# Optimization experiments

Measured on AMD Instinct MI355X. Metric: run time of the kernel, lower is better.

Reference implementation:

```python
import jax, jax.numpy as jnp
from jax import lax
import numpy as np

D_MODEL = 1024
BATCH = 16
SEQ = 256
DEPTH = 4
DEC_BATCH = 8
DEC_SEQ = 2048
PAST_LEN = 256

GRID_W = 64
N_EVEN = (DEPTH + 1) // 2
N_ODD = DEPTH // 2
D_FF = 4 * D_MODEL
EPS = 1e-6
ROPE_BASE = 10000.0
CHUNK = 64
Q_BLOCK = 128
H_A = 4
DK_A = 64
DV_A = 128
GATE_RANK = 16
GATE_NORM = 16.0
H_B = 4
DK_B = 64
DV_B = 128
H_C = 8
Q_LORA = 256
KV_LORA = 256
QK_NOPE = 128
QK_ROPE = 64
V_HEAD_C = 128
A_QK = H_A * DK_A
A_V = H_A * DV_A
B_QK = H_B * DK_B
B_V = H_B * DV_B
EVEN_SPLITS = (A_QK, A_QK, A_V, A_V, 2 * GATE_RANK, B_QK, B_QK, B_V, B_V)
EVEN_IN = 2 * A_QK + 2 * A_V + 2 * GATE_RANK + 2 * B_QK + 2 * B_V
EVEN_OUT = A_V + B_V
ODD_SPLITS = (Q_LORA, KV_LORA, QK_ROPE)
ODD_IN = Q_LORA + KV_LORA + QK_ROPE


def rms_norm(x, g=None):
    xf = x.astype(jnp.float32)
    y = xf * lax.rsqrt(jnp.mean(jnp.square(xf), axis=-1, keepdims=True) + EPS)
    if g is not None:
        y = y * g.astype(jnp.float32)
    return y.astype(x.dtype)


def split_cols(x, sizes):
    return jnp.split(x, np.cumsum(sizes)[:-1].tolist(), axis=-1)


def ada_mod(cond, w_ada, b_ada):
    m = jnp.einsum('bd,de->be', jax.nn.silu(cond), w_ada) + b_ada
    return jnp.split(m[:, None, :], 6, axis=-1)


def pre_norm_mod(x, g, shift, scale):
    return rms_norm(x, g) * (1.0 + scale) + shift


def post_norm_residual(x, y, g, gate):
    return x + gate * rms_norm(y, g)


def sq_relu_mlp(h, w1, w2):
    u = jax.nn.relu(jnp.einsum('bld,df->blf', h, w1))
    return jnp.einsum('blf,fd->bld', jnp.square(u), w2)


def axial_rope(rows, rot_dim):
    row = jnp.repeat(jnp.arange(rows), GRID_W).astype(jnp.float32)
    col = jnp.tile(jnp.arange(GRID_W), rows).astype(jnp.float32)
    n_freq = rot_dim // 4
    inv = ROPE_BASE ** (-jnp.arange(n_freq, dtype=jnp.float32) / n_freq)
    ang = jnp.concatenate([row[:, None] * inv, col[:, None] * inv], axis=-1)
    return jnp.cos(ang), jnp.sin(ang)


def apply_rope(x, cos, sin):
    half = x.shape[-1] // 2
    xf = x.astype(jnp.float32)
    x1, x2 = xf[..., :half], xf[..., half:]
    c, s = cos[None, :, None, :], sin[None, :, None, :]
    return jnp.concatenate([x1 * c - x2 * s, x1 * s + x2 * c], axis=-1).astype(x.dtype)


def chunked_gated_scan(q, k, v, log_a, s0):
    nb, L, H, _ = q.shape
    dv = v.shape[-1]
    n = L // CHUNK

    def to_chunks(t):
        t = t.astype(jnp.float32).reshape(nb, n, CHUNK, H, t.shape[-1])
        return jnp.transpose(t, (1, 0, 3, 2, 4))

    qc, kc, vc, gc = to_chunks(q), to_chunks(k), to_chunks(v), to_chunks(log_a)
    causal_in_chunk = jnp.tril(jnp.ones((CHUNK, CHUNK), dtype=bool))

    def step(S, inp):
        qi, ki, vi, gi = inp
        b = jnp.cumsum(gi, axis=2)
        b_last = b[:, :, -1:, :]
        q_dec = qi * jnp.exp(b)
        k_inv = ki * jnp.exp(-b)
        a = jnp.where(causal_in_chunk, jnp.einsum('bhik,bhjk->bhij', q_dec, k_inv), 0.0)
        o = jnp.einsum('bhik,bhkv->bhiv', q_dec, S) + jnp.einsum('bhij,bhjv->bhiv', a, vi)
        k_up = ki * jnp.exp(b_last - b)
        S_new = jnp.exp(b_last[:, :, 0, :])[..., None] * S + jnp.einsum('bhjk,bhjv->bhkv', k_up, vi)
        return S_new, o

    S_fin, oc = lax.scan(step, s0.astype(jnp.float32), (qc, kc, vc, gc))
    o = jnp.transpose(oc, (1, 0, 3, 2, 4)).reshape(nb, L, H, dv)
    return o.astype(q.dtype), S_fin


def bidir_scan(q, k, v, log_a_fwd, log_a_bwd, s_fwd, s_bwd):
    flip = lambda t: jnp.flip(t, axis=1)
    o_f, S_f = chunked_gated_scan(q, k, v, log_a_fwd, s_fwd)
    o_b, S_b = chunked_gated_scan(flip(q), flip(k), flip(v), flip(log_a_bwd), s_bwd)
    return o_f + flip(o_b), S_f, S_b


def even_mixer(h, w_in, w_gk2, b_gk2, gla_norm, ret_decay, w_out, s_gla, s_ret, rope):
    nb, L, _ = h.shape
    proj = jnp.einsum('bld,de->ble', h, w_in)
    qa, ka, va, ga, gk_lr, qb, kb, vb, gb = split_cols(proj, EVEN_SPLITS)
    qa = qa.reshape(nb, L, H_A, DK_A) * DK_A ** -0.5
    ka = ka.reshape(nb, L, H_A, DK_A)
    va = va.reshape(nb, L, H_A, DV_A)
    gate_pre = jnp.einsum('bldr,drk->bldk', gk_lr.reshape(nb, L, 2, GATE_RANK), w_gk2) + b_gk2
    log_a = (jax.nn.log_sigmoid(gate_pre.astype(jnp.float32)) / GATE_NORM).reshape(nb, L, 2, H_A, DK_A)
    o_a, sa_f, sa_b = bidir_scan(qa, ka, va, log_a[:, :, 0], log_a[:, :, 1], s_gla[:, 0], s_gla[:, 1])
    o_a = rms_norm(o_a, gla_norm).reshape(nb, L, A_V) * jax.nn.silu(ga)
    qb = qb.reshape(nb, L, H_B, DK_B)
    kb = kb.reshape(nb, L, H_B, DK_B) * DK_B ** -0.5
    vb = vb.reshape(nb, L, H_B, DV_B)
    if rope is not None:
        qb, kb = apply_rope(qb, *rope), apply_rope(kb, *rope)
    log_g = -jnp.exp(ret_decay.astype(jnp.float32))
    g_f = jnp.broadcast_to(log_g[0][:, None], (nb, L, H_B, DK_B))
    g_b = jnp.broadcast_to(log_g[1][:, None], (nb, L, H_B, DK_B))
    o_b, sb_f, sb_b = bidir_scan(qb, kb, vb, g_f, g_b, s_ret[:, 0], s_ret[:, 1])
    o_b = rms_norm(o_b).reshape(nb, L, B_V) * jax.nn.silu(gb)
    y = jnp.einsum('ble,ed->bld', jnp.concatenate([o_a, o_b], axis=-1), w_out)
    return y, jnp.stack([sa_f, sa_b], axis=1), jnp.stack([sb_f, sb_b], axis=1)


def blocked_attention(q, k, v):
    nb, Lq, H, dq = q.shape
    dv = v.shape[-1]
    scale = dq ** -0.5
    kf, vf = k.astype(jnp.float32), v.astype(jnp.float32)
    qblocks = jnp.moveaxis(q.reshape(nb, Lq // Q_BLOCK, Q_BLOCK, H, dq), 1, 0)

    def one_block(qi):
        s = jnp.einsum('bqhd,bkhd->bhqk', qi.astype(jnp.float32), kf) * scale
        p = jax.nn.softmax(s, axis=-1)
        return jnp.einsum('bhqk,bkhv->bqhv', p, vf).astype(q.dtype)

    out = lax.map(one_block, qblocks)
    return jnp.moveaxis(out, 0, 1).reshape(nb, Lq, H, dv)


def mla_expand(ckv, kpe, w_kv_b, rope):
    nb, L, _ = ckv.shape
    kv = jnp.einsum('blr,re->ble', ckv, w_kv_b).reshape(nb, L, H_C, QK_NOPE + V_HEAD_C)
    k_pe = kpe[:, :, None, :]
    if rope is not None:
        k_pe = apply_rope(k_pe, *rope)
    k = jnp.concatenate([kv[..., :QK_NOPE], jnp.broadcast_to(k_pe, (nb, L, H_C, QK_ROPE))], axis=-1)
    return k, kv[..., QK_NOPE:]


def mla_mixer(h, w_in, q_a_norm, w_q_b, kv_a_norm, w_kv_b, w_out, rope, ckv_ctx=None, kpe_ctx=None):
    nb, L, _ = h.shape
    q_lat, ckv, kpe = split_cols(jnp.einsum('bld,de->ble', h, w_in), ODD_SPLITS)
    q = jnp.einsum('blr,re->ble', rms_norm(q_lat, q_a_norm), w_q_b).reshape(nb, L, H_C, QK_NOPE + QK_ROPE)
    ckv = rms_norm(ckv, kv_a_norm)
    k, v = mla_expand(ckv, kpe, w_kv_b, rope)
    if rope is not None:
        q = jnp.concatenate([q[..., :QK_NOPE], apply_rope(q[..., QK_NOPE:], *rope)], axis=-1)
    if ckv_ctx is not None:
        k_c, v_c = mla_expand(ckv_ctx, kpe_ctx, w_kv_b, None)
        k = jnp.concatenate([k_c, k], axis=1)
        v = jnp.concatenate([v_c, v], axis=1)
    o = blocked_attention(q, k, v)
    y = jnp.einsum('ble,ed->bld', o.reshape(nb, L, H_C * V_HEAD_C), w_out)
    return y, ckv, kpe


def setup_inputs(seed: int = 0) -> dict:
    key = jax.random.key(seed)
    ks = iter(jax.random.split(key, 32))
    nrm = lambda shape, scale: jax.random.normal(next(ks), shape, jnp.float32) * scale
    gain = lambda shape: 1.0 + nrm(shape, 0.05)
    decay_init = jnp.log(-jnp.log1p(-(2.0 ** (-5.0 - jnp.arange(H_B, dtype=jnp.float32)))))
    return {
        'x_prompt': nrm((BATCH, SEQ, D_MODEL), 1.0),
        'x_sample': nrm((DEC_BATCH, DEC_SEQ, D_MODEL), 1.0),
        'cache_ckv': nrm((DEC_BATCH, N_ODD, PAST_LEN, KV_LORA), 1.0),
        'cache_kpe': nrm((DEC_BATCH, N_ODD, PAST_LEN, QK_ROPE), 1.0),
        'state_gla': nrm((DEC_BATCH, N_EVEN, 2, H_A, DK_A, DV_A), 1.0),
        'state_ret': nrm((DEC_BATCH, N_EVEN, 2, H_B, DK_B, DV_B), 1.0),
        'c': nrm((DEC_BATCH, D_MODEL), 1.0),
        'c_ctx': nrm((D_MODEL,), 1.0),
        'w_ada': nrm((DEPTH, D_MODEL, 6 * D_MODEL), 0.5 * D_MODEL ** -0.5),
        'b_ada': nrm((DEPTH, 6 * D_MODEL), 0.02),
        'norm_mix_pre': gain((DEPTH, D_MODEL)),
        'norm_mix_post': gain((DEPTH, D_MODEL)),
        'norm_mlp_pre': gain((DEPTH, D_MODEL)),
        'norm_mlp_post': gain((DEPTH, D_MODEL)),
        'w_in_even': nrm((N_EVEN, D_MODEL, EVEN_IN), D_MODEL ** -0.5),
        'w_gk2': nrm((N_EVEN, 2, GATE_RANK, A_QK), GATE_RANK ** -0.5),
        'b_gk2': nrm((N_EVEN, 2, A_QK), 0.1),
        'gla_norm': gain((N_EVEN, DV_A)),
        'ret_decay': decay_init + nrm((N_EVEN, 2, H_B), 0.05),
        'w_out_even': nrm((N_EVEN, EVEN_OUT, D_MODEL), EVEN_OUT ** -0.5),
        'w_in_odd': nrm((N_ODD, D_MODEL, ODD_IN), D_MODEL ** -0.5),
        'q_a_norm': gain((N_ODD, Q_LORA)),
        'w_q_b': nrm((N_ODD, Q_LORA, H_C * (QK_NOPE + QK_ROPE)), Q_LORA ** -0.5),
        'kv_a_norm': gain((N_ODD, KV_LORA)),
        'w_kv_b': nrm((N_ODD, KV_LORA, H_C * (QK_NOPE + V_HEAD_C)), KV_LORA ** -0.5),
        'w_out_odd': nrm((N_ODD, H_C * V_HEAD_C, D_MODEL), (H_C * V_HEAD_C) ** -0.5),
        'w_mlp1': nrm((DEPTH, D_MODEL, D_FF), D_MODEL ** -0.5),
        'w_mlp2': nrm((DEPTH, D_FF, D_MODEL), D_FF ** -0.5),
    }


def reference(x_prompt, x_sample, cache_ckv, cache_kpe, state_gla, state_ret, c, c_ctx,
              w_ada, b_ada, norm_mix_pre, norm_mix_post, norm_mlp_pre, norm_mlp_post,
              w_in_even, w_gk2, b_gk2, gla_norm, ret_decay, w_out_even,
              w_in_odd, q_a_norm, w_q_b, kv_a_norm, w_kv_b, w_out_odd,
              w_mlp1, w_mlp2):
    n_lat = x_sample.shape[1]
    rows = n_lat // GRID_W
    rope_ret = axial_rope(rows, DK_B)
    rope_mla = axial_rope(rows, QK_ROPE)
    nb_ctx = x_prompt.shape[0]
    zero_gla = jnp.zeros((nb_ctx, 2, H_A, DK_A, DV_A), jnp.float32)
    zero_ret = jnp.zeros((nb_ctx, 2, H_B, DK_B, DV_B), jnp.float32)

    xc, xl = x_prompt, x_sample
    new_ckv, new_kpe, new_gla, new_ret = [], [], [], []
    for l in range(DEPTH):
        i = l // 2
        sh1c, sc1c, gt1c, sh2c, sc2c, gt2c = ada_mod(c_ctx[None, :], w_ada[l], b_ada[l])
        sh1l, sc1l, gt1l, sh2l, sc2l, gt2l = ada_mod(c, w_ada[l], b_ada[l])
        hc = pre_norm_mod(xc, norm_mix_pre[l], sh1c, sc1c)
        hl = pre_norm_mod(xl, norm_mix_pre[l], sh1l, sc1l)
# ... rest of the reference not shown
```

## Files before the change

### kernel.hip

```cpp
#include <hip/hip_runtime.h>
#include <hip/hip_bf16.h>
#include <cstdio>
#include <cstdint>
namespace pg8 {
#define PG8_LAS __attribute__((address_space(3)))
typedef unsigned short bf16_t;
typedef short bf16x8 __attribute__((ext_vector_type(8)));
typedef float f32x4 __attribute__((ext_vector_type(4)));
typedef unsigned u32x4 __attribute__((ext_vector_type(4)));
constexpr int BM = 256, BK = 64, HALF = 128, HTB = HALF * BK * 2  , STAGE_BYTES = 8 * HTB, NXCD = 8, WGM = 8;

__host__ __device__ __forceinline__ int lds_byte(int r, int c) { const int st = (r >> 4) * 2 + (c >> 5), rr = r & 15, cc = c & 31, ob = rr * 64 + cc * 2; return st * 1024 + (ob ^ (((ob >> 9) & 1) << 5)); }
__host__ __device__ __forceinline__ void stage_rc(int b, int& R, int& C) { const int st = b / 1024, sb = b % 1024, swz = sb ^ (((sb >> 9) & 1) << 5); R = (st >> 1) * 16 + swz / 64; C = (st & 1) * 32 + (swz % 64) / 2; }
__host__ __device__ __forceinline__ int perm32(int rho) { const int n = rho >> 4, i = rho & 15; return 8 * (i >> 2) + 4 * n + (i & 3); }

struct Unit { int pm, pn, ks, kt0, nt; };
struct Gemm { const bf16_t* A; const bf16_t* Bt; int M, N, K; };

struct StaticOrder {
    int nM, nN, nwg, G, c, ntk;
    __host__ __device__ void init(int M, int N, int G_, int c_, int K) { nM = M / BM; nN = N / BM; nwg = nM * nN; G = G_; c = c_; ntk = K / BK; }
    __host__ __device__ bool next(int i, Unit& u) const { return map((long)i * G + c, u); }
    __host__ __device__ bool map(long L, Unit& u) const {
        if (L >= nwg) return false;
// ... 56 lines not shown
            for (int m = 0; m < 4; ++m) { bf16_t* rowp = O + (size_t)(row0 + ai * HALF + m * 16) * ldc + col0;
#pragma unroll
                for (int bj = 0; bj < 2; ++bj) { f32x4 v0 = acc[ai][bj][m][0], v1 = acc[ai][bj][m][1];
                    if (ACT == 1) {
#pragma unroll
                        for (int j = 0; j < 4; ++j) { const float a = fmaxf(v0[j], 0.f), b = fmaxf(v1[j], 0.f); v0[j] = a * a; v1[j] = b * b; } }
                    u32x4 w; w.x = cvt_pk_bf16(v0[0], v0[1]); w.y = cvt_pk_bf16(v0[2], v0[3]); w.z = cvt_pk_bf16(v1[0], v1[1]); w.w = cvt_pk_bf16(v1[2], v1[3]);
                    *(u32x4*)(rowp + bj * HALF) = w; } }
    }
};
struct EpiProj {
    static constexpr bool PERM = true, AFTER_DRAIN = false;
    bf16_t* O; int ldc;
    __device__ __forceinline__ void operator()(const f32x4 (&acc)[2][2][4][2], const Unit& u, int wr, int wc, int fr, int fq) const {
        const int row0 = u.pm * BM + wr * 64 + fr;
        if (u.pn < 12) {
            const int col0 = u.pn * BM + wc * 32 + 8 * fq;
#pragma unroll
            for (int ai = 0; ai < 2; ++ai)
#pragma unroll
                for (int m = 0; m < 4; ++m) { bf16_t* rowp = O + (size_t)(row0 + ai * HALF + m * 16) * ldc + col0;
#pragma unroll
                    for (int bj = 0; bj < 2; ++bj) { const f32x4 v0 = acc[ai][bj][m][0], v1 = acc[ai][bj][m][1];
                        u32x4 w; w.x = cvt_pk_bf16(v0[0], v0[1]); w.y = cvt_pk_bf16(v0[2], v0[3]); w.z = cvt_pk_bf16(v1[0], v1[1]); w.w = cvt_pk_bf16(v1[2], v1[3]);
                        *(u32x4*)(rowp + bj * HALF) = w; } }
        } else if (wc == 0) {
            const int col0 = 3072 + 32 * (u.ks < 0 ? 0 : u.ks) + 8 * fq;
#pragma unroll
            for (int ai = 0; ai < 2; ++ai)
#pragma unroll
                for (int m = 0; m < 4; ++m) { const f32x4 v0 = acc[ai][0][m][0], v1 = acc[ai][0][m][1];
                    u32x4 w; w.x = cvt_pk_bf16(v0[0], v0[1]); w.y = cvt_pk_bf16(v0[2], v0[3]); w.z = cvt_pk_bf16(v1[0], v1[1]); w.w = cvt_pk_bf16(v1[2], v1[3]);
                    *(u32x4*)(O + (size_t)(row0 + ai * HALF + m * 16) * ldc + col0) = w; }
        }
    }
};
struct EpiYsplit {
    static constexpr bool PERM = true, AFTER_DRAIN = false;
    bf16_t* Y; bf16_t* SL;
    __device__ __forceinline__ void operator()(const f32x4 (&acc)[2][2][4][2], const Unit& u, int wr, int wc, int fr, int fq) const {
        const int row0 = u.pm * BM + wr * 64 + fr; const int col0 = u.pn * BM + wc * 32 + 8 * fq;
        if (u.ks < 0) {
// ... 56 lines not shown
                                   if (grow < 4096) *(f32x4*)(out_ckv + ((size_t)((grow >> 8) * 2 + li) * 256 + (grow & 255)) * 256 + col) = v; } } }
        } else if (wc < 2) {
#pragma unroll
            for (int ai = 0; ai < 2; ++ai)
#pragma unroll
                for (int m = 0; m < 4; ++m) { const int r = ai * HALF + wr * 64 + m * 16 + fr; const int grow = u.pm * BM + r;
#pragma unroll
                    for (int n = 0; n < 2; ++n) { const int col = wc * 32 + n * 16 + 4 * fq; const f32x4 v = acc[ai][0][m][n];
                        *(f32x4*)(KPERAW + (size_t)grow * 64 + col) = v;
                        if (grow < 4096) *(f32x4*)(out_kpe + ((size_t)((grow >> 8) * 2 + li) * 256 + (grow & 255)) * 64 + col) = v; } }
        }
    }
};

template <class Epi, class Sched, bool ALIGN_EPI = false, bool SP2 = false>
__device__ __forceinline__ void gemm_phase(PG8_LAS unsigned char* lds, const Gemm g, const Sched& S, const Epi& E, const int tid) {
    const int  wid = __builtin_amdgcn_readfirstlane(tid >> 6), lane = tid & 63, wr = wid >> 2, wc = wid & 3, fr = lane & 15, fq = lane >> 4;
    const int K = g.K;
    unsigned voffA[2], voffB[2];
#pragma unroll
    for (int i = 0; i < 2; ++i) { int R, C; stage_rc(tid * 16 + i * 8192, R, C); const int Rb = Epi::PERM ? ((R & ~31) + perm32(R & 31)) : R;
        voffA[i] = (unsigned)(R * K + C) * 2u; voffB[i] = (unsigned)(Rb * K + C) * 2u; }
    const size_t kstep = (size_t)(BK * 2);
    const size_t hstep = (size_t)HALF * K * 2;
    const size_t tstep = 2 * hstep;
    const unsigned ldsw = (unsigned)wid * 1024u;
    const int aoff = lds_byte(wr * 64 + fr, fq * 8), boff = lds_byte(wc * 32 + fr, fq * 8);
#define PG8_SA(b, h) (((b) * 2 + (h)) * HTB)
#define PG8_SB(b, h) ((4 + (b) * 2 + (h)) * HTB)
#define PG8_STAGE(bufoff, gbase, voff) do { _Pragma("unroll") for (int _i = 0; _i < 2; ++_i) \
        __builtin_amdgcn_global_load_lds((const unsigned*)((const char*)(gbase) + (voff)[_i]), (PG8_LAS unsigned*)(lds + (bufoff) + ldsw + _i * 8192), 16, 0, 0); } while (0)
#define PG8_LDA(dst, b, h) do { _Pragma("unroll") for (int m = 0; m < 4; ++m) _Pragma("unroll") for (int k = 0; k < 2; ++k) dst[m][k] = *(const PG8_LAS bf16x8*)(lds + PG8_SA(b, h) + aoff + m * 2048 + k * 1024); } while (0)
#define PG8_LDB(dst, b, h) do { _Pragma("unroll") for (int n = 0; n < 2; ++n) _Pragma("unroll") for (int k = 0; k < 2; ++k) dst[n][k] = *(const PG8_LAS bf16x8*)(lds + PG8_SB(b, h) + boff + n * 2048 + k * 1024); } while (0)
#define PG8_MMA(ai, bj, At, Bt) do { __builtin_amdgcn_s_setprio(1); _Pragma("unroll") for (int m = 0; m < 4; ++m) _Pragma("unroll") for (int n = 0; n < 2; ++n) _Pragma("unroll") for (int k = 0; k < 2; ++k) \
        acc[ai][bj][m][n] = __builtin_amdgcn_mfma_f32_16x16x32_bf16(Bt[n][k], At[m][k], acc[ai][bj][m][n], 0, 0, 0); __builtin_amdgcn_s_setprio(0); } while (0)
#define PG8_WAIT_V(n) asm volatile("s_waitcnt vmcnt(" #n ")" ::: "memory")
#define PG8_WAIT_L(n) asm volatile("s_waitcnt lgkmcnt(" #n ")" ::: "memory")
#define PG8_BAR __builtin_amdgcn_s_barrier()
#define PG8_SCHED __builtin_amdgcn_sched_barrier(0)
    Unit cur, nxt; int ui = 0;
    if (!S.next(0, cur)) return;
    f32x4 acc[2][2][4][2];
#pragma unroll
    for (int a = 0; a < 2; ++a)
#pragma unroll
        for (int b = 0; b < 2; ++b)
#pragma unroll
            for (int m = 0; m < 4; ++m)
#pragma unroll
                for (int n = 0; n < 2; ++n) acc[a][b][m][n] = (f32x4){0.f, 0.f, 0.f, 0.f};
    bf16x8 At[4][2], B0[2][2], B1[2][2];
    const char* cA = (const char*)g.A + (size_t)cur.pm * tstep + (size_t)cur.kt0 * kstep; const char* cB = (const char*)g.Bt + (size_t)cur.pn * tstep + (size_t)cur.kt0 * kstep;
    S.a_ready(cur);
    if constexpr (SP2) {
        PG8_STAGE(PG8_SB(0, 0), cB, voffB); PG8_STAGE(PG8_SB(0, 1), cB + hstep, voffB); PG8_STAGE(PG8_SA(0, 0), cA, voffA); PG8_STAGE(PG8_SA(0, 1), cA + hstep, voffA);
        if (wr == 1) PG8_BAR;
        PG8_WAIT_V(2); PG8_BAR;
        PG8_STAGE(PG8_SB(1, 0), cB + kstep, voffB); PG8_STAGE(PG8_SA(1, 0), cA + kstep, voffA); PG8_STAGE(PG8_SB(1, 1), cB + hstep + kstep, voffB);
        PG8_WAIT_V(6); PG8_BAR;
    } else {
        PG8_STAGE(PG8_SB(0, 0), cB, voffB); PG8_STAGE(PG8_SA(0, 0), cA, voffA); PG8_STAGE(PG8_SB(0, 1), cB + hstep, voffB); PG8_STAGE(PG8_SA(0, 1), cA + hstep, voffA);
        if (wr == 1) PG8_BAR;
        PG8_WAIT_V(4); PG8_BAR;
        PG8_STAGE(PG8_SB(1, 0), cB + kstep, voffB); PG8_STAGE(PG8_SA(1, 0), cA + kstep, voffA); PG8_STAGE(PG8_SB(1, 1), cB + hstep + kstep, voffB);
        PG8_WAIT_V(6); PG8_BAR;
    }
    for (;;) {
        const bool has_next = S.next(ui + 1, nxt);
        const char* nA = has_next ? (const char*)g.A + (size_t)nxt.pm * tstep + (size_t)nxt.kt0 * kstep : cA; const char* nB = has_next ? (const char*)g.Bt + (size_t)nxt.pn * tstep + (size_t)nxt.kt0 * kstep : cB;
        const int nt = cur.nt;
        for (int t = 0; t < nt; t += 2) {
            const bool last = (t == nt - 2);
            const char* a1 = cA + (size_t)(t + 1) * kstep;
            const char* a2 = last ? nA : cA + (size_t)(t + 2) * kstep; const char* b2 = last ? nB : cB + (size_t)(t + 2) * kstep;
            const char* a3 = a2 + kstep; const char* b3 = b2 + kstep;
            if (last && has_next) S.a_ready(nxt);
            if constexpr (SP2) {
            PG8_LDB(B0, 0, 0); PG8_LDB(B1, 0, 1); PG8_SCHED; PG8_LDA(At, 0, 0); PG8_STAGE(PG8_SA(1, 1), a1 + hstep, voffA);
            PG8_WAIT_V(8); PG8_WAIT_L(0); PG8_BAR; PG8_MMA(0, 0, At, B0); PG8_MMA(0, 1, At, B1); PG8_BAR; PG8_SCHED;
            PG8_LDA(At, 0, 1); PG8_STAGE(PG8_SB(0, 0), b2, voffB); PG8_STAGE(PG8_SB(0, 1), b2 + hstep, voffB); PG8_STAGE(PG8_SA(0, 0), a2, voffA);
            PG8_WAIT_V(8); PG8_WAIT_L(0); PG8_BAR; PG8_MMA(1, 0, At, B0); PG8_MMA(1, 1, At, B1); PG8_BAR; PG8_SCHED;
            PG8_LDB(B0, 1, 0); PG8_LDB(B1, 1, 1); PG8_SCHED; PG8_LDA(At, 1, 0); PG8_STAGE(PG8_SA(0, 1), a2 + hstep, voffA);
            PG8_WAIT_V(8); PG8_WAIT_L(0); PG8_BAR; PG8_MMA(0, 0, At, B0); PG8_MMA(0, 1, At, B1); PG8_BAR; PG8_SCHED;
            PG8_LDA(At, 1, 1); PG8_STAGE(PG8_SB(1, 0), b3, voffB); PG8_STAGE(PG8_SB(1, 1), b3 + hstep, voffB); PG8_STAGE(PG8_SA(1, 0), a3, voffA);
            PG8_WAIT_V(8); PG8_WAIT_L(0); PG8_BAR; PG8_MMA(1, 0, At, B0); PG8_MMA(1, 1, At, B1); PG8_BAR; PG8_SCHED;
            } else {
            PG8_LDB(B0, 0, 0); PG8_SCHED; PG8_LDA(At, 0, 0); PG8_STAGE(PG8_SA(1, 1), a1 + hstep, voffA);
            PG8_WAIT_L(8); PG8_BAR; PG8_WAIT_L(0); PG8_MMA(0, 0, At, B0); PG8_BAR; PG8_SCHED;
            PG8_LDB(B1, 0, 1); PG8_STAGE(PG8_SB(0, 0), b2, voffB);
            PG8_BAR; PG8_WAIT_L(0); PG8_MMA(0, 1, At, B1); PG8_BAR;
            PG8_LDA(At, 0, 1); PG8_STAGE(PG8_SA(0, 0), a2, voffA);
            PG8_BAR; PG8_WAIT_L(0); PG8_MMA(1, 0, At, B0); PG8_BAR; PG8_SCHED;
            PG8_STAGE(PG8_SB(0, 1), b2 + hstep, voffB);
            PG8_WAIT_V(6); PG8_BAR; PG8_MMA(1, 1, At, B1); PG8_BAR;
            PG8_LDB(B0, 1, 0); PG8_SCHED; PG8_LDA(At, 1, 0); PG8_STAGE(PG8_SA(0, 1), a2 + hstep, voffA);
            PG8_WAIT_L(8); PG8_BAR; PG8_WAIT_L(0); PG8_MMA(0, 0, At, B0); PG8_BAR; PG8_SCHED;
            PG8_LDB(B1, 1, 1); PG8_STAGE(PG8_SB(1, 0), b3, voffB);
            PG8_BAR; PG8_WAIT_L(0); PG8_MMA(0, 1, At, B1); PG8_BAR;
            PG8_LDA(At, 1, 1); PG8_STAGE(PG8_SA(1, 0), a3, voffA);
            PG8_BAR; PG8_WAIT_L(0); PG8_MMA(1, 0, At, B0); PG8_BAR; PG8_SCHED;
            PG8_STAGE(PG8_SB(1, 1), b3 + hstep, voffB);
            PG8_WAIT_V(6); PG8_BAR; PG8_MMA(1, 1, At, B1); PG8_BAR;
            }
        }
        if constexpr (ALIGN_EPI) { if (wr == 0) PG8_BAR; }
        if constexpr (!Epi::AFTER_DRAIN) { E(acc, cur, wr, wc, fr, fq); S.done(cur); }
        if (!has_next) break;
#pragma unroll
        for (int a = 0; a < 2; ++a)
#pragma unroll
            for (int b = 0; b < 2; ++b)
#pragma unroll
                for (int m = 0; m < 4; ++m)
#pragma unroll
                    for (int n = 0; n < 2; ++n) acc[a][b][m][n] = (f32x4){0.f, 0.f, 0.f, 0.f};
        cur = nxt; cA = nA; cB = nB; ++ui;
        if constexpr (ALIGN_EPI) { if (wr == 1) PG8_BAR; }
    }
    PG8_WAIT_V(0);
    if constexpr (!ALIGN_EPI) { if (wr == 0) PG8_BAR; }
    PG8_BAR;
    if constexpr (Epi::AFTER_DRAIN) { E.fused(acc, cur, wr, wc, fr, fq, lds, wid, lane); S.done(cur); }
#undef PG8_SA
#undef PG8_SB
#undef PG8_STAGE
#undef PG8_LDA
#undef PG8_LDB
#undef PG8_MMA
#undef PG8_WAIT_V
#undef PG8_WAIT_L
#undef PG8_BAR
#undef PG8_SCHED
}
// ... 110 lines not shown
        } else {
            __builtin_amdgcn_fence(__ATOMIC_ACQUIRE, "agent");
            asm volatile("s_waitcnt vmcnt(0)" ::: "memory");
            XB_SPIN(xb_ld(&bar[XB_XGEN(b.x)]) == gen, bar);
        }
        asm volatile("s_waitcnt vmcnt(0)" ::: "memory");
    }
    __syncthreads();
}

struct Params { const float* in[28]; float* out; unsigned char* ws; int ph_lo, ph_hi, use_bar, pad; };
enum { I_XP = 0, I_XS, I_CCKV, I_CKPE, I_SGLA, I_SRET, I_C, I_CCTX, I_WADA, I_BADA, I_NMIXPRE, I_NMIXPOST, I_NMLPPRE, I_NMLPPOST,
       I_WINE, I_WGK2, I_BGK2, I_GLAN, I_RDEC, I_WOUTE, I_WINO, I_QAN, I_WQB, I_KVAN, I_WKVB, I_WOUTO, I_W1, I_W2 };
struct Frame { LAS unsigned char* lds; int tid, lane, wave, vcu, G, bid; };
constexpr int LDS_PT = LDS_MISC + 256;
__device__ __forceinline__ const void* ldp(LAS unsigned char* lds, int i) {
    const volatile LAS unsigned* p = (const volatile LAS unsigned*)(lds + LDS_PT) + 2 * i;
    const unsigned lo = __builtin_amdgcn_readfirstlane(p[0]), hi = __builtin_amdgcn_readfirstlane(p[1]);
    return (const void*)(const GAS void*)(((unsigned long long)hi << 32) | lo);
}
#define PIN(i) ((const float*)ldp(F.lds, (i)))
#define POUT ((float*)ldp(F.lds, 28))
#define PWS ((unsigned char*)ldp(F.lds, 29))

__device__ __forceinline__ void p0_transpose_item(const float* W, int K, int N, bf16* WT, int kb, int n0, int dn0, LAS float* scr, int lane) {
    const int k0 = 64 * kb;
    f32x4 wv[8];
#pragma unroll
    for (int i = 0; i < 8; ++i) wv[i] = __builtin_nontemporal_load((const f32x4*)(W + (size_t)(k0 + 8 * i + (lane >> 3)) * N + n0 + 4 * (lane & 7)));
#pragma unroll
    for (int i = 0; i < 8; ++i) { LAS float* d = scr + (8 * i + (lane >> 3)) * 33 + 4 * (lane & 7); d[0] = wv[i][0]; d[1] = wv[i][1]; d[2] = wv[i][2]; d[3] = wv[i][3]; }
    LDS_WAIT(); asm volatile("" ::: "memory");
    const int c = lane & 7;
#pragma unroll
// ... 59 lines not shown
            SEG((omask >> l) & 1, I_OE, { const int kb = q / 32, n0 = (q % 32) * 32;
                p0_transpose_item(PIN(I_WOUTO) + (size_t)l * 1024 * 1024, 1024, 1024, (bf16*)(ws + WS_WOUTO) + (size_t)l * 1024 * 1024, kb, n0, n0, scr, F.lane); });
        }
#pragma unroll
        for (int l = 0; l < 4; ++l) {
            SEG((mmask >> l) & 1, I_M1, { const int kb = q / 128, n0 = (q % 128) * 32;
                p0_transpose_item(PIN(I_W1) + (size_t)l * 1024 * 4096, 1024, 4096, (bf16*)(ws + WS_W1) + (size_t)l * 4096 * 1024, kb, n0, n0, scr, F.lane); });
            SEG((mmask >> l) & 1, I_M2, { const int kb = q / 32, n0 = (q % 32) * 32;
                p0_transpose_item(PIN(I_W2) + (size_t)l * 4096 * 1024, 4096, 1024, (bf16*)(ws + WS_W2) + (size_t)l * 1024 * 4096, kb, n0, n0, scr, F.lane); });
        }
#undef SEG
    }
    const int gt = wgi * 512 + F.tid, NGT = nwg * 512;
#pragma unroll
    for (int l = 0; l < 2; ++l) {
        if ((eimask >> l) & 1) for (int i = gt; i < 224 * 128; i += NGT) *(GAS v4u*)((bf16*)(ws + WS_WINE) + ((size_t)l * EVEN_NP + EVEN_N) * 1024 + (size_t)i * 8) = (v4u){0u, 0u, 0u, 0u};
        if ((omask >> l) & 1) for (int i = gt; i < 192 * 128; i += NGT) *(GAS v4u*)((bf16*)(ws + WS_WINO) + ((size_t)l * ODD_NP + ODD_N) * 1024 + (size_t)i * 8) = (v4u){0u, 0u, 0u, 0u};
    }
}
__device__ __forceinline__ void p0_prologue(Frame& F, const Params& P) {
    unsigned char* ws = PWS;
    setup_work(F, P, F.vcu, F.G, 0x5, 0x5, 0x3, 0x3, 0x0);
    const int gt = F.vcu * 512 + F.tid, NGT = F.G * 512;
    for (int i = gt; i < 2048 * 32; i += NGT) { const int t = i >> 5, j = i & 31; const float inv = powf(10000.0f, -(float)(j & 15) / 16.0f);
        const float ang = (float)(j < 16 ? (t >> 6) : (t & 63)) * inv;
        ((float*)(ws + WS_ROPE))[i] = cosf(ang); ((float*)(ws + WS_ROPE))[65536 + i] = sinf(ang); }
}

__device__ __forceinline__ void row_y(f32x4 (&yv)[4], const bf16* Y, const bf16* SL, int row, int l4) {
    if (row < 16384) {
#pragma unroll
        for (int j = 0; j < 4; ++j) { const v2u yw = __builtin_nontemporal_load((const v2u*)(Y + (size_t)row * D + l4 + 256 * j)); yv[j] = (f32x4){bflo(yw.x), bfhi(yw.x), bflo(yw.y), bfhi(yw.y)}; }
// ... 518 lines not shown
            __syncthreads();
            attn_unit(F, Q + (size_t)qrow0 * 1536 + h * 192, KV + (size_t)kvrow0 * 2048 + h * 256, KPE + (size_t)kvrow0 * 64, OB + (size_t)qrow0 * D + h * 128, nkeys, ROPE, tpos0);
        }
    }
}

constexpr int N_PHASES = 2 + 2 * 16;
__global__ void __launch_bounds__(NWAVES * 64, 2) hyb_fwd(Params P) {
    extern __shared__ __attribute__((aligned(16))) unsigned char lds_raw[];
    Frame F;
    F.lds = (LAS unsigned char*)lds_raw;
    F.tid = threadIdx.x; F.lane = F.tid & 63; F.wave = __builtin_amdgcn_readfirstlane(F.tid >> 6);
    F.G = gridDim.x; { const int bx = blockIdx.x; F.vcu = (F.G % 8 == 0) ? (bx % 8) * (F.G / 8) + bx / 8 : bx; }
    volatile LAS unsigned* MISC = (volatile LAS unsigned*)(F.lds + LDS_MISC);
    if (F.tid < 64) MISC[F.tid] = 0u;
    if (F.tid < 30) { const unsigned long long v = F.tid < 28 ? (unsigned long long)P.in[F.tid] : (F.tid == 28 ? (unsigned long long)P.out : (unsigned long long)P.ws);
        volatile LAS unsigned* pt = (volatile LAS unsigned*)(F.lds + LDS_PT) + 2 * F.tid; pt[0] = (unsigned)v; pt[1] = (unsigned)(v >> 32); }
    __syncthreads();
    const int use_bar = P.use_bar, ph_hi = P.ph_hi;
    XcdBarrier bar; bar.bar = (unsigned*)(PWS + WS_CTL) + 4096; bar.x = 0; bar.st = nullptr;
    if (use_bar) bar = xcd_barrier_post((unsigned*)(PWS + WS_CTL) + 4096, MISC + 8);

    for (int ph = P.ph_lo; ph < ph_hi; ++ph) {
#define REFRESH_ID() do { int t_ = threadIdx.x; asm volatile("" : "+v"(t_)); F.tid = t_; F.lane = t_ & 63; F.wave = __builtin_amdgcn_readfirstlane(t_ >> 6); \
          int g_ = gridDim.x, b_ = blockIdx.x; asm volatile("" : "+s"(g_), "+s"(b_)); F.G = g_; F.vcu = (g_ % 8 == 0) ? (b_ % 8) * (g_ / 8) + b_ / 8 : b_; F.bid = b_; } while (0)
        REFRESH_ID();
        unsigned char* ws = PWS;
        bf16* XBF = (bf16*)(POUT + OUT_Y);
        bf16* HB = (bf16*)(ws + WS_HB); bf16* YB = (bf16*)(ws + WS_Y); const bf16* SL = (const bf16*)(ws + WS_SLAB);
        const float* MOD = (const float*)(ws + WS_MOD);
        if (ph == 0) { p0_prologue(F, P); }
        else if (ph == 1) {
            const float* m0 = MOD;
            row_pass(F, PIN(I_XP), PIN(I_XS), true, nullptr, nullptr, nullptr, nullptr, nullptr, PIN(I_NMIXPRE), m0 + 1024, m0, HB, false, true);
        } else {
            const int q = ph - 2, pair = q / 16, r = q % 16; const bool odd = r >= 8; const int l = 2 * pair + (odd ? 1 : 0), k = odd ? r - 8 : r;
            const float* ml = MOD + (size_t)l * 9 * 6144;
            const int kind = k < 3 ? (odd ? 10 + k : (k == 2 ? 8 : k)) : (k == 3 ? 2 : k == 4 ? 3 : k == 5 ? 4 : k == 6 ? 5 : 6);
            if (kind == 0) {
                pg8::Gemm g{HB, (const bf16*)(ws + WS_WINE) + (size_t)pair * EVEN_NP * 1024, M, EVEN_NP, 1024}; pg8::EvenInOrder S; S.init(F.G, F.bid);
                pg8::EpiProj E{(bf16*)(ws + WS_BIG), EVEN_NP};
                pg8::gemm_phase<pg8::EpiProj, pg8::EvenInOrder, true, true>(F.lds, g, S, E, F.tid);
            } else if (kind == 1) {
                scan_phase(F, P, pair);
            } else if (kind == 8) {
                scan_combine(F, P, pair);
            } else if (kind == 2) {
                const bf16* W = odd ? (const bf16*)(ws + WS_WOUTO) + (size_t)pair * 1024 * 1024 : (const bf16*)(ws + WS_WOUTE) + (size_t)pair * 1024 * 1024;
                pg8::Gemm g{HB, W, M, 1024, 1024}; pg8::TailSplitOrder S; S.init(F.bid, 1024, 0);
                pg8::EpiYsplit E{YB, (bf16*)(ws + WS_SLAB)};
                pg8::gemm_phase<pg8::EpiYsplit, pg8::TailSplitOrder, true, true>(F.lds, g, S, E, F.tid);
            } else if (kind == 3) {
                row_pass(F, PIN(I_XP), PIN(I_XS), l == 0, XBF, YB, SL, PIN(I_NMIXPOST) + l * 1024, ml + 2048, PIN(I_NMLPPRE) + l * 1024, ml + 4096, ml + 3072, HB, true, true);
            } else if (kind == 4) {
                pg8::Gemm g{HB, (const bf16*)(ws + WS_W1) + (size_t)l * 4096 * 1024, M, FF, 1024}; pg8::StaticOrder S; S.init(M, FF, F.G, F.bid, 1024);
                pg8::EpiBf16<1> E{(bf16*)(ws + WS_BIG), FF};
                pg8::gemm_phase<pg8::EpiBf16<1>, pg8::StaticOrder, true, true>(F.lds, g, S, E, F.tid);
            } else if (kind == 5) {
                pg8::Gemm g{(const bf16*)(ws + WS_BIG), (const bf16*)(ws + WS_W2) + (size_t)l * 1024 * 4096, M, 1024, FF}; pg8::TailSplitOrder S; S.init(F.bid, FF, 0);
                pg8::EpiYsplit E{YB, (bf16*)(ws + WS_SLAB)};
                pg8::gemm_phase<pg8::EpiYsplit, pg8::TailSplitOrder, true, true>(F.lds, g, S, E, F.tid);
            } else if (kind == 6) {
                const float* mn = ml + 9 * 6144;
                if (l < 3) row_pass(F, nullptr, nullptr, false, XBF, YB, SL, PIN(I_NMLPPOST) + l * 1024, ml + 5120, PIN(I_NMIXPRE) + (l + 1) * 1024, mn + 1024, mn, HB, true, true);
                else { bar.bar = (unsigned*)(PWS + WS_CTL) + 4096; row_pass_final(F, bar, XBF, POUT + OUT_Y, YB, SL, PIN(I_NMLPPOST) + l * 1024, ml + 5120); }
            } else if (kind == 10) {
                pg8::Gemm g{HB, (const bf16*)(ws + WS_WINO) + (size_t)pair * ODD_NP * 1024, M, ODD_NP, 1024}; pg8::StaticOrder S; S.init(M, ODD_NP, F.G, F.bid, 1024);
                pg8::EpiOddIn E{(bf16*)(ws + WS_QN), (bf16*)(ws + WS_ACKV), (float*)(ws + WS_Y), POUT + OUT_CKV, POUT + OUT_KPE,
                                PIN(I_QAN) + pair * 256, PIN(I_KVAN) + pair * 256, pair};
                pg8::gemm_phase<pg8::EpiOddIn, pg8::StaticOrder, false, true>(F.lds, g, S, E, F.tid);
                REFRESH_ID(); cache_pass(F, P, pair);
            } else if (kind == 11) {
                kpe_pass(F, P, pair); REFRESH_ID();
                { pg8::Gemm g{(const bf16*)(ws + WS_QN), (const bf16*)(ws + WS_WQB) + (size_t)pair * 1536 * 256, M, 1536, 256}; pg8::StaticOrder S; S.init(M, 1536, F.G, F.bid, 256);
                  pg8::EpiBf16<0> E{(bf16*)(ws + WS_Q), 1536};
                  pg8::gemm_phase<pg8::EpiBf16<0>, pg8::StaticOrder, true, true>(F.lds, g, S, E, F.tid); }
                REFRESH_ID();
                { pg8::Gemm g{(const bf16*)(ws + WS_ACKV), (const bf16*)(ws + WS_WKVB) + (size_t)pair * 2048 * 256, MKV, 2048, 256}; pg8::StaticOrder S; S.init(MKV, 2048, F.G, F.bid, 256);
                  pg8::EpiBf16<0> E{(bf16*)(ws + WS_KV), 2048};
                  pg8::gemm_phase<pg8::EpiBf16<0>, pg8::StaticOrder, true, true>(F.lds, g, S, E, F.tid); }
            } else if (kind == 12) {
                attn_phase(F, P, pair);
            }
        }
        if (ph + 1 < ph_hi) { if (use_bar) { bar.bar = (unsigned*)(PWS + WS_CTL) + 4096; xcd_barrier(bar); } else { VM_WAIT(); __syncthreads(); } }
    }
}

extern "C" void kernel_launch(void* const* d_in, const int* in_sizes, int n_in, void* d_out, int out_size, void* d_ws, size_t ws_size, hipStream_t stream) {
    static int grid = 0;
    if (grid == 0) {
        if (n_in != 28 || out_size != 27787264 || ws_size < WS_END) { fprintf(stderr, "kernel_launch: unexpected shapes: n_in %d out %d ws %zu (need >= %zu)\n", n_in, out_size, ws_size, (size_t)WS_END); grid = -1; return; }
        int dev = 0, cus = 0, per_cu = 0;
        if (hipGetDevice(&dev) != hipSuccess || hipDeviceGetAttribute(&cus, hipDeviceAttributeMultiprocessorCount, dev) != hipSuccess) { grid = -1; return; }
        if (hipFuncSetAttribute((const void*)hyb_fwd, hipFuncAttributeMaxDynamicSharedMemorySize, LDS_BYTES) != hipSuccess) { fprintf(stderr, "kernel_launch: hipFuncSetAttribute failed\n"); grid = -1; return; }
// ... 15 lines not shown
```

Before: 3.063 ms.

## Rework GEMM staging with inline-asm LDS loads and peeled first K-pair

New measurement: 3.052 ms. Within noise of the previous version (-0.4%).

```diff
diff --git a/kernel.hip b/kernel.hip
--- a/kernel.hip
+++ b/kernel.hip
@@ -94,7 +94,7 @@
     bf16_t* O; int ldc;
     __device__ __forceinline__ void operator()(const f32x4 (&acc)[2][2][4][2], const Unit& u, int wr, int wc, int fr, int fq) const {
         const int row0 = u.pm * BM + wr * 64 + fr;
-        if (u.pn < 12) {
+        if (u.ks < 0) {
             const int col0 = u.pn * BM + wc * 32 + 8 * fq;
 #pragma unroll
             for (int ai = 0; ai < 2; ++ai)
@@ -105,7 +105,7 @@
                         u32x4 w; w.x = cvt_pk_bf16(v0[0], v0[1]); w.y = cvt_pk_bf16(v0[2], v0[3]); w.z = cvt_pk_bf16(v1[0], v1[1]); w.w = cvt_pk_bf16(v1[2], v1[3]);
                         *(u32x4*)(rowp + bj * HALF) = w; } }
         } else if (wc == 0) {
-            const int col0 = 3072 + 32 * (u.ks < 0 ? 0 : u.ks) + 8 * fq;
+            const int col0 = 3072 + 32 * u.ks + 8 * fq;
 #pragma unroll
             for (int ai = 0; ai < 2; ++ai)
 #pragma unroll
@@ -192,7 +192,8 @@
 };
 
 template <class Epi, class Sched, bool ALIGN_EPI = false, bool SP2 = false>
-__device__ __forceinline__ void gemm_phase(PG8_LAS unsigned char* lds, const Gemm g, const Sched& S, const Epi& E, const int tid) {
+__device__ __forceinline__ void gemm_phase(PG8_LAS unsigned char* lds, const Gemm g, const Sched& S, const Epi& E, const int tid, const void* scratch) {
+    static_assert(SP2, "only the two-super-phase K-loop is kept");
     const int  wid = __builtin_amdgcn_readfirstlane(tid >> 6), lane = tid & 63, wr = wid >> 2, wc = wid & 3, fr = lane & 15, fq = lane >> 4;
     const int K = g.K;
     unsigned voffA[2], voffB[2];
@@ -203,11 +204,13 @@
     const size_t hstep = (size_t)HALF * K * 2;
     const size_t tstep = 2 * hstep;
     const unsigned ldsw = (unsigned)wid * 1024u;
+    const unsigned ldsa = (unsigned)(size_t)lds + ldsw;
     const int aoff = lds_byte(wr * 64 + fr, fq * 8), boff = lds_byte(wc * 32 + fr, fq * 8);
 #define PG8_SA(b, h) (((b) * 2 + (h)) * HTB)
 #define PG8_SB(b, h) ((4 + (b) * 2 + (h)) * HTB)
-#define PG8_STAGE(bufoff, gbase, voff) do { _Pragma("unroll") for (int _i = 0; _i < 2; ++_i) \
-        __builtin_amdgcn_global_load_lds((const unsigned*)((const char*)(gbase) + (voff)[_i]), (PG8_LAS unsigned*)(lds + (bufoff) + ldsw + _i * 8192), 16, 0, 0); } while (0)
+#define PG8_STAGE(bufoff, gbase, voff) do { _Pragma("unroll") for (int _i = 0; _i < 2; ++_i) { unsigned sv_; \
+        asm volatile("s_mov_b32 %0, m0\n\ts_mov_b32 m0, %3\n\ts_nop 0\n\tglobal_load_lds_dwordx4 %1, %2\n\ts_mov_b32 m0, %0" \
+                     : "=&s"(sv_) : "v"((voff)[_i]), "s"((const char*)(gbase)), "s"(ldsa + (unsigned)((bufoff) + _i * 8192)) : "memory"); } } while (0)
 #define PG8_LDA(dst, b, h) do { _Pragma("unroll") for (int m = 0; m < 4; ++m) _Pragma("unroll") for (int k = 0; k < 2; ++k) dst[m][k] = *(const PG8_LAS bf16x8*)(lds + PG8_SA(b, h) + aoff + m * 2048 + k * 1024); } while (0)
 #define PG8_LDB(dst, b, h) do { _Pragma("unroll") for (int n = 0; n < 2; ++n) _Pragma("unroll") for (int k = 0; k < 2; ++k) dst[n][k] = *(const PG8_LAS bf16x8*)(lds + PG8_SB(b, h) + boff + n * 2048 + k * 1024); } while (0)
 #define PG8_MMA(ai, bj, At, Bt) do { __builtin_amdgcn_s_setprio(1); _Pragma("unroll") for (int m = 0; m < 4; ++m) _Pragma("unroll") for (int n = 0; n < 2; ++n) _Pragma("unroll") for (int k = 0; k < 2; ++k) \
@@ -230,59 +233,47 @@
     bf16x8 At[4][2], B0[2][2], B1[2][2];
     const char* cA = (const char*)g.A + (size_t)cur.pm * tstep + (size_t)cur.kt0 * kstep; const char* cB = (const char*)g.Bt + (size_t)cur.pn * tstep + (size_t)cur.kt0 * kstep;
     S.a_ready(cur);
-    if constexpr (SP2) {
-        PG8_STAGE(PG8_SB(0, 0), cB, voffB); PG8_STAGE(PG8_SB(0, 1), cB + hstep, voffB); PG8_STAGE(PG8_SA(0, 0), cA, voffA); PG8_STAGE(PG8_SA(0, 1), cA + hstep, voffA);
-        if (wr == 1) PG8_BAR;
-        PG8_WAIT_V(2); PG8_BAR;
-        PG8_STAGE(PG8_SB(1, 0), cB + kstep, voffB); PG8_STAGE(PG8_SA(1, 0), cA + kstep, voffA); PG8_STAGE(PG8_SB(1, 1), cB + hstep + kstep, voffB);
-        PG8_WAIT_V(6); PG8_BAR;
-    } else {
-        PG8_STAGE(PG8_SB(0, 0), cB, voffB); PG8_STAGE(PG8_SA(0, 0), cA, voffA); PG8_STAGE(PG8_SB(0, 1), cB + hstep, voffB); PG8_STAGE(PG8_SA(0, 1), cA + hstep, voffA);
-        if (wr == 1) PG8_BAR;
-        PG8_WAIT_V(4); PG8_BAR;
-        PG8_STAGE(PG8_SB(1, 0), cB + kstep, voffB); PG8_STAGE(PG8_SA(1, 0), cA + kstep, voffA); PG8_STAGE(PG8_SB(1, 1), cB + hstep + kstep, voffB);
-        PG8_WAIT_V(6); PG8_BAR;
-    }
+    PG8_STAGE(PG8_SB(0, 0), cB, voffB); PG8_STAGE(PG8_SB(0, 1), cB + hstep, voffB); PG8_STAGE(PG8_SA(0, 0), cA, voffA); PG8_STAGE(PG8_SA(0, 1), cA + hstep, voffA);
+    if (wr == 1) PG8_BAR;
+    PG8_WAIT_V(2); PG8_BAR;
+    PG8_STAGE(PG8_SB(1, 0), cB + kstep, voffB); PG8_STAGE(PG8_SA(1, 0), cA + kstep, voffA); PG8_STAGE(PG8_SB(1, 1), cB + hstep + kstep, voffB);
+    PG8_WAIT_V(6); PG8_BAR;
+    PG8_STAGE(PG8_SA(1, 1), cA + kstep + hstep, voffA);
+    { const unsigned doff = ((unsigned)__builtin_amdgcn_workgroup_id_x() * 8u + (unsigned)wid) * 64u;
+#pragma unroll
+      for (int j = 0; j < 16; ++j) asm volatile("global_store_dword %0, %0, %1" :: "v"(doff), "s"(scratch) : "memory"); }
+#define PG8_PAIR(WV) \
+              \
+            PG8_LDB(B0, 0, 0); PG8_LDB(B1, 0, 1); PG8_SCHED; PG8_LDA(At, 0, 0); \
+            PG8_WAIT_V(WV); PG8_WAIT_L(0); PG8_BAR; PG8_MMA(0, 0, At, B0); PG8_MMA(0, 1, At, B1); PG8_BAR; PG8_SCHED; \
+              \
+            PG8_LDA(At, 0, 1); PG8_STAGE(PG8_SB(0, 0), b2, voffB); PG8_STAGE(PG8_SB(0, 1), b2 + hstep, voffB); PG8_STAGE(PG8_SA(0, 0), a2, voffA); \
+            PG8_WAIT_V(WV); PG8_WAIT_L(0); PG8_BAR; PG8_MMA(1, 0, At, B0); PG8_MMA(1, 1, At, B1); PG8_BAR; PG8_SCHED; \
+              \
+            PG8_LDB(B0, 1, 0); PG8_LDB(B1, 1, 1); PG8_SCHED; PG8_LDA(At, 1, 0); PG8_STAGE(PG8_SA(0, 1), a2 + hstep, voffA); \
+            PG8_WAIT_V(WV); PG8_WAIT_L(0); PG8_BAR; PG8_MMA(0, 0, At, B0); PG8_MMA(0, 1, At, B1); PG8_BAR; PG8_SCHED; \
+              \
+            PG8_LDA(At, 1, 1); PG8_STAGE(PG8_SB(1, 0), b3, voffB); PG8_STAGE(PG8_SB(1, 1), b3 + hstep, voffB); PG8_STAGE(PG8_SA(1, 0), a3, voffA); \
+            PG8_WAIT_V(8); PG8_WAIT_L(0); PG8_BAR; PG8_MMA(1, 0, At, B0); PG8_MMA(1, 1, At, B1); PG8_BAR; PG8_SCHED; \
+            PG8_STAGE(PG8_SA(1, 1), a3 + hstep, voffA); PG8_SCHED;
     for (;;) {
         const bool has_next = S.next(ui + 1, nxt);
         const char* nA = has_next ? (const char*)g.A + (size_t)nxt.pm * tstep + (size_t)nxt.kt0 * kstep : cA; const char* nB = has_next ? (const char*)g.Bt + (size_t)nxt.pn * tstep + (size_t)nxt.kt0 * kstep : cB;
         const int nt = cur.nt;
-        for (int t = 0; t < nt; t += 2) {
+        {
+            const char* a2 = cA + 2 * kstep; const char* b2 = cB + 2 * kstep; const char* a3 = a2 + kstep; const char* b3 = b2 + kstep;
+            PG8_PAIR(24)
+        }
+        for (int t = 2; t < nt; t += 2) {
             const bool last = (t == nt - 2);
-            const char* a1 = cA + (size_t)(t + 1) * kstep;
             const char* a2 = last ? nA : cA + (size_t)(t + 2) * kstep; const char* b2 = last ? nB : cB + (size_t)(t + 2) * kstep;
             const char* a3 = a2 + kstep; const char* b3 = b2 + kstep;
             if (last && has_next) S.a_ready(nxt);
-            if constexpr (SP2) {
-            PG8_LDB(B0, 0, 0); PG8_LDB(B1, 0, 1); PG8_SCHED; PG8_LDA(At, 0, 0); PG8_STAGE(PG8_SA(1, 1), a1 + hstep, voffA);
-            PG8_WAIT_V(8); PG8_WAIT_L(0); PG8_BAR; PG8_MMA(0, 0, At, B0); PG8_MMA(0, 1, At, B1); PG8_BAR; PG8_SCHED;
-            PG8_LDA(At, 0, 1); PG8_STAGE(PG8_SB(0, 0), b2, voffB); PG8_STAGE(PG8_SB(0, 1), b2 + hstep, voffB); PG8_STAGE(PG8_SA(0, 0), a2, voffA);
-            PG8_WAIT_V(8); PG8_WAIT_L(0); PG8_BAR; PG8_MMA(1, 0, At, B0); PG8_MMA(1, 1, At, B1); PG8_BAR; PG8_SCHED;
-            PG8_LDB(B0, 1, 0); PG8_LDB(B1, 1, 1); PG8_SCHED; PG8_LDA(At, 1, 0); PG8_STAGE(PG8_SA(0, 1), a2 + hstep, voffA);
-            PG8_WAIT_V(8); PG8_WAIT_L(0); PG8_BAR; PG8_MMA(0, 0, At, B0); PG8_MMA(0, 1, At, B1); PG8_BAR; PG8_SCHED;
-            PG8_LDA(At, 1, 1); PG8_STAGE(PG8_SB(1, 0), b3, voffB); PG8_STAGE(PG8_SB(1, 1), b3 + hstep, voffB); PG8_STAGE(PG8_SA(1, 0), a3, voffA);
-            PG8_WAIT_V(8); PG8_WAIT_L(0); PG8_BAR; PG8_MMA(1, 0, At, B0); PG8_MMA(1, 1, At, B1); PG8_BAR; PG8_SCHED;
-            } else {
-            PG8_LDB(B0, 0, 0); PG8_SCHED; PG8_LDA(At, 0, 0); PG8_STAGE(PG8_SA(1, 1), a1 + hstep, voffA);
-            PG8_WAIT_L(8); PG8_BAR; PG8_WAIT_L(0); PG8_MMA(0, 0, At, B0); PG8_BAR; PG8_SCHED;
-            PG8_LDB(B1, 0, 1); PG8_STAGE(PG8_SB(0, 0), b2, voffB);
-            PG8_BAR; PG8_WAIT_L(0); PG8_MMA(0, 1, At, B1); PG8_BAR;
-            PG8_LDA(At, 0, 1); PG8_STAGE(PG8_SA(0, 0), a2, voffA);
-            PG8_BAR; PG8_WAIT_L(0); PG8_MMA(1, 0, At, B0); PG8_BAR; PG8_SCHED;
-            PG8_STAGE(PG8_SB(0, 1), b2 + hstep, voffB);
-            PG8_WAIT_V(6); PG8_BAR; PG8_MMA(1, 1, At, B1); PG8_BAR;
-            PG8_LDB(B0, 1, 0); PG8_SCHED; PG8_LDA(At, 1, 0); PG8_STAGE(PG8_SA(0, 1), a2 + hstep, voffA);
-            PG8_WAIT_L(8); PG8_BAR; PG8_WAIT_L(0); PG8_MMA(0, 0, At, B0); PG8_BAR; PG8_SCHED;
-            PG8_LDB(B1, 1, 1); PG8_STAGE(PG8_SB(1, 0), b3, voffB);
-            PG8_BAR; PG8_WAIT_L(0); PG8_MMA(0, 1, At, B1); PG8_BAR;
-            PG8_LDA(At, 1, 1); PG8_STAGE(PG8_SA(1, 0), a3, voffA);
-            PG8_BAR; PG8_WAIT_L(0); PG8_MMA(1, 0, At, B0); PG8_BAR; PG8_SCHED;
-            PG8_STAGE(PG8_SB(1, 1), b3 + hstep, voffB);
-            PG8_WAIT_V(6); PG8_BAR; PG8_MMA(1, 1, At, B1); PG8_BAR;
-            }
+            PG8_PAIR(8)
         }
         if constexpr (ALIGN_EPI) { if (wr == 0) PG8_BAR; }
-        if constexpr (!Epi::AFTER_DRAIN) { E(acc, cur, wr, wc, fr, fq); S.done(cur); }
+        if constexpr (!Epi::AFTER_DRAIN) { int l_ = (int)__builtin_amdgcn_mbcnt_hi(~0u, __builtin_amdgcn_mbcnt_lo(~0u, 0u)); asm volatile("" : "+v"(l_));
+            E(acc, cur, wr, wc, l_ & 15, l_ >> 4); S.done(cur); }
         if (!has_next) break;
 #pragma unroll
         for (int a = 0; a < 2; ++a)
@@ -295,6 +286,7 @@
         cur = nxt; cA = nA; cB = nB; ++ui;
         if constexpr (ALIGN_EPI) { if (wr == 1) PG8_BAR; }
     }
+#undef PG8_PAIR
     PG8_WAIT_V(0);
     if constexpr (!ALIGN_EPI) { if (wr == 0) PG8_BAR; }
     PG8_BAR;
@@ -435,10 +427,12 @@
        I_WINE, I_WGK2, I_BGK2, I_GLAN, I_RDEC, I_WOUTE, I_WINO, I_QAN, I_WQB, I_KVAN, I_WKVB, I_WOUTO, I_W1, I_W2 };
 struct Frame { LAS unsigned char* lds; int tid, lane, wave, vcu, G, bid; };
 constexpr int LDS_PT = LDS_MISC + 256;
-__device__ __forceinline__ const void* ldp(LAS unsigned char* lds, int i) {
-    const volatile LAS unsigned* p = (const volatile LAS unsigned*)(lds + LDS_PT) + 2 * i;
-    const unsigned lo = __builtin_amdgcn_readfirstlane(p[0]), hi = __builtin_amdgcn_readfirstlane(p[1]);
-    return (const void*)(const GAS void*)(((unsigned long long)hi << 32) | lo);
+#define KAS __attribute__((address_space(4)))
+__device__ __forceinline__ const void* ldp(LAS unsigned char*, int i) {
+    unsigned off = (unsigned)i * 8u; asm volatile("" : "+s"(off));
+    const KAS unsigned char* ka = (const KAS unsigned char*)__builtin_amdgcn_kernarg_segment_ptr();
+    const unsigned long long v = *(const KAS unsigned long long*)(ka + off);
+    return (const void*)(const GAS void*)v;
 }
 #define PIN(i) ((const float*)ldp(F.lds, (i)))
 #define POUT ((float*)ldp(F.lds, 28))
@@ -528,8 +522,8 @@
     const int gt = wgi * 512 + F.tid, NGT = nwg * 512;
 #pragma unroll
     for (int l = 0; l < 2; ++l) {
-        if ((eimask >> l) & 1) for (int i = gt; i < 224 * 128; i += NGT) *(GAS v4u*)((bf16*)(ws + WS_WINE) + ((size_t)l * EVEN_NP + EVEN_N) * 1024 + (size_t)i * 8) = (v4u){0u, 0u, 0u, 0u};
-        if ((omask >> l) & 1) for (int i = gt; i < 192 * 128; i += NGT) *(GAS v4u*)((bf16*)(ws + WS_WINO) + ((size_t)l * ODD_NP + ODD_N) * 1024 + (size_t)i * 8) = (v4u){0u, 0u, 0u, 0u};
+        if ((eimask >> l) & 1) { v4u z_ = {0u, 0u, 0u, 0u}; asm volatile("" : "+v"(z_)); for (int i = gt; i < 224 * 128; i += NGT) *(GAS v4u*)((bf16*)(ws + WS_WINE) + ((size_t)l * EVEN_NP + EVEN_N) * 1024 + (size_t)i * 8) = z_; }
+        if ((omask >> l) & 1) { v4u z_ = {0u, 0u, 0u, 0u}; asm volatile("" : "+v"(z_)); for (int i = gt; i < 192 * 128; i += NGT) *(GAS v4u*)((bf16*)(ws + WS_WINO) + ((size_t)l * ODD_NP + ODD_N) * 1024 + (size_t)i * 8) = z_; }
     }
 }
 __device__ __forceinline__ void p0_prologue(Frame& F, const Params& P) {
@@ -1078,8 +1072,6 @@
     F.G = gridDim.x; { const int bx = blockIdx.x; F.vcu = (F.G % 8 == 0) ? (bx % 8) * (F.G / 8) + bx / 8 : bx; }
     volatile LAS unsigned* MISC = (volatile LAS unsigned*)(F.lds + LDS_MISC);
     if (F.tid < 64) MISC[F.tid] = 0u;
-    if (F.tid < 30) { const unsigned long long v = F.tid < 28 ? (unsigned long long)P.in[F.tid] : (F.tid == 28 ? (unsigned long long)P.out : (unsigned long long)P.ws);
-        volatile LAS unsigned* pt = (volatile LAS unsigned*)(F.lds + LDS_PT) + 2 * F.tid; pt[0] = (unsigned)v; pt[1] = (unsigned)(v >> 32); }
     __syncthreads();
     const int use_bar = P.use_bar, ph_hi = P.ph_hi;
     XcdBarrier bar; bar.bar = (unsigned*)(PWS + WS_CTL) + 4096; bar.x = 0; bar.st = nullptr;
@@ -1104,7 +1096,7 @@
             if (kind == 0) {
                 pg8::Gemm g{HB, (const bf16*)(ws + WS_WINE) + (size_t)pair * EVEN_NP * 1024, M, EVEN_NP, 1024}; pg8::EvenInOrder S; S.init(F.G, F.bid);
                 pg8::EpiProj E{(bf16*)(ws + WS_BIG), EVEN_NP};
-                pg8::gemm_phase<pg8::EpiProj, pg8::EvenInOrder, true, true>(F.lds, g, S, E, F.tid);
+                pg8::gemm_phase<pg8::EpiProj, pg8::EvenInOrder, true, true>(F.lds, g, S, E, F.tid, PWS + WS_CTL + 512 * 1024);
             } else if (kind == 1) {
                 scan_phase(F, P, pair);
             } else if (kind == 8) {
@@ -1113,17 +1105,17 @@
                 const bf16* W = odd ? (const bf16*)(ws + WS_WOUTO) + (size_t)pair * 1024 * 1024 : (const bf16*)(ws + WS_WOUTE) + (size_t)pair * 1024 * 1024;
                 pg8::Gemm g{HB, W, M, 1024, 1024}; pg8::TailSplitOrder S; S.init(F.bid, 1024, 0);
                 pg8::EpiYsplit E{YB, (bf16*)(ws + WS_SLAB)};
-                pg8::gemm_phase<pg8::EpiYsplit, pg8::TailSplitOrder, true, true>(F.lds, g, S, E, F.tid);
+                pg8::gemm_phase<pg8::EpiYsplit, pg8::TailSplitOrder, true, true>(F.lds, g, S, E, F.tid, PWS + WS_CTL + 512 * 1024);
             } else if (kind == 3) {
                 row_pass(F, PIN(I_XP), PIN(I_XS), l == 0, XBF, YB, SL, PIN(I_NMIXPOST) + l * 1024, ml + 2048, PIN(I_NMLPPRE) + l * 1024, ml + 4096, ml + 3072, HB, true, true);
             } else if (kind == 4) {
                 pg8::Gemm g{HB, (const bf16*)(ws + WS_W1) + (size_t)l * 4096 * 1024, M, FF, 1024}; pg8::StaticOrder S; S.init(M, FF, F.G, F.bid, 1024);
                 pg8::EpiBf16<1> E{(bf16*)(ws + WS_BIG), FF};
-                pg8::gemm_phase<pg8::EpiBf16<1>, pg8::StaticOrder, true, true>(F.lds, g, S, E, F.tid);
+                pg8::gemm_phase<pg8::EpiBf16<1>, pg8::StaticOrder, true, true>(F.lds, g, S, E, F.tid, PWS + WS_CTL + 512 * 1024);
             } else if (kind == 5) {
                 pg8::Gemm g{(const bf16*)(ws + WS_BIG), (const bf16*)(ws + WS_W2) + (size_t)l * 1024 * 4096, M, 1024, FF}; pg8::TailSplitOrder S; S.init(F.bid, FF, 0);
                 pg8::EpiYsplit E{YB, (bf16*)(ws + WS_SLAB)};
-                pg8::gemm_phase<pg8::EpiYsplit, pg8::TailSplitOrder, true, true>(F.lds, g, S, E, F.tid);
+                pg8::gemm_phase<pg8::EpiYsplit, pg8::TailSplitOrder, true, true>(F.lds, g, S, E, F.tid, PWS + WS_CTL + 512 * 1024);
             } else if (kind == 6) {
                 const float* mn = ml + 9 * 6144;
                 if (l < 3) row_pass(F, nullptr, nullptr, false, XBF, YB, SL, PIN(I_NMLPPOST) + l * 1024, ml + 5120, PIN(I_NMIXPRE) + (l + 1) * 1024, mn + 1024, mn, HB, true, true);
@@ -1132,17 +1124,17 @@
                 pg8::Gemm g{HB, (const bf16*)(ws + WS_WINO) + (size_t)pair * ODD_NP * 1024, M, ODD_NP, 1024}; pg8::StaticOrder S; S.init(M, ODD_NP, F.G, F.bid, 1024);
                 pg8::EpiOddIn E{(bf16*)(ws + WS_QN), (bf16*)(ws + WS_ACKV), (float*)(ws + WS_Y), POUT + OUT_CKV, POUT + OUT_KPE,
                                 PIN(I_QAN) + pair * 256, PIN(I_KVAN) + pair * 256, pair};
-                pg8::gemm_phase<pg8::EpiOddIn, pg8::StaticOrder, false, true>(F.lds, g, S, E, F.tid);
+                pg8::gemm_phase<pg8::EpiOddIn, pg8::StaticOrder, false, true>(F.lds, g, S, E, F.tid, PWS + WS_CTL + 512 * 1024);
                 REFRESH_ID(); cache_pass(F, P, pair);
             } else if (kind == 11) {
                 kpe_pass(F, P, pair); REFRESH_ID();
                 { pg8::Gemm g{(const bf16*)(ws + WS_QN), (const bf16*)(ws + WS_WQB) + (size_t)pair * 1536 * 256, M, 1536, 256}; pg8::StaticOrder S; S.init(M, 1536, F.G, F.bid, 256);
                   pg8::EpiBf16<0> E{(bf16*)(ws + WS_Q), 1536};
-                  pg8::gemm_phase<pg8::EpiBf16<0>, pg8::StaticOrder, true, true>(F.lds, g, S, E, F.tid); }
+                  pg8::gemm_phase<pg8::EpiBf16<0>, pg8::StaticOrder, true, true>(F.lds, g, S, E, F.tid, PWS + WS_CTL + 512 * 1024); }
                 REFRESH_ID();
                 { pg8::Gemm g{(const bf16*)(ws + WS_ACKV), (const bf16*)(ws + WS_WKVB) + (size_t)pair * 2048 * 256, MKV, 2048, 256}; pg8::StaticOrder S; S.init(MKV, 2048, F.G, F.bid, 256);
                   pg8::EpiBf16<0> E{(bf16*)(ws + WS_KV), 2048};
-                  pg8::gemm_phase<pg8::EpiBf16<0>, pg8::StaticOrder, true, true>(F.lds, g, S, E, F.tid); }
+                  pg8::gemm_phase<pg8::EpiBf16<0>, pg8::StaticOrder, true, true>(F.lds, g, S, E, F.tid, PWS + WS_CTL + 512 * 1024); }
             } else if (kind == 12) {
                 attn_phase(F, P, pair);
             }
```
